# Kernel tuning notes

Measured on AMD Instinct MI355X. Metric: run time of the kernel, lower is better.

Reference implementation:

```python
import math, functools
import jax, jax.numpy as jnp
from jax import lax
import numpy as np

D_MODEL = 1024
BATCH = 4
SEQ = 4096
DEPTH = 4
DEC_BATCH = 8
DEC_SEQ = 64
PAST_LEN = 1024

CHUNK = 64
Q_BLOCK = 128
HEAD_DIM = 64
D_RWKV = D_MODEL // 2
N_RWKV_HEADS = D_RWKV // HEAD_DIM
LORA_DECAY = 64
LORA_ICLR = 64
N_DIFF_HEADS = D_MODEL // (4 * HEAD_DIM)
D_DIFF = N_DIFF_HEADS * 2 * HEAD_DIM
PLE_DIM = 256
NORM_EPS = 1e-6
GN_EPS = 64e-5
SUBLN_EPS = 1e-5
NEG_INF = -1e30
SHIFT_COLS = 3 * D_RWKV + LORA_DECAY + LORA_ICLR
RWKV_SIZES = (D_RWKV, D_RWKV, D_RWKV, LORA_DECAY, LORA_ICLR)
IN_SIZES = (SHIFT_COLS, D_RWKV, D_DIFF, D_DIFF, D_DIFF, D_DIFF, D_MODEL, D_MODEL)
IN_COLS = SHIFT_COLS + D_RWKV + 4 * D_DIFF + 2 * D_MODEL


def _split_points(sizes):
    return [int(s) for s in np.cumsum(sizes)[:-1]]


def rms_norm(x, g, eps=NORM_EPS):
    xf = x.astype(jnp.float32)
    y = xf * lax.rsqrt(jnp.mean(xf * xf, axis=-1, keepdims=True) + eps)
    return (y * g.astype(jnp.float32)).astype(x.dtype)


def head_group_norm(o, g, b):
    mu = jnp.mean(o, axis=-1, keepdims=True)
    var = jnp.mean(jnp.square(o - mu), axis=-1, keepdims=True)
    hn = o.shape[-2:]
    y = (o - mu) * lax.rsqrt(var + GN_EPS)
    y = y * g.astype(jnp.float32).reshape(hn) + b.astype(jnp.float32).reshape(hn)
    return y.reshape(o.shape[:-2] + (hn[0] * hn[1],))


def alibi_slopes():
    return jnp.asarray([2.0 ** (-8.0 * (h + 1) / N_DIFF_HEADS) for h in range(N_DIFF_HEADS)], dtype=jnp.float32)


def diff_attend(q, k, v, q_pos, k_pos, lam):
    s = jnp.einsum('bqhmd,bkhmd->bhmqk', q, k).astype(jnp.float32) * (HEAD_DIM ** -0.5)
    dist = jnp.abs(q_pos[:, None] - k_pos[None, :]).astype(jnp.float32)
    bias = -alibi_slopes()[:, None, None] * dist
    allowed = (k_pos[None, :] // CHUNK) <= (q_pos[:, None] // CHUNK)
    s = jnp.where(allowed, s + bias[:, None], NEG_INF)
    p = jax.nn.softmax(s, axis=-1)
    attn = p[:, :, 0] - lam * p[:, :, 1]
    return jnp.einsum('bhqk,bkhe->bqhe', attn.astype(v.dtype), v)


def prompt_attention(q, k, v, lam):
    b, t = q.shape[:2]
    nb = t // Q_BLOCK
    pos = jnp.arange(t, dtype=jnp.int32)
    qb = jnp.moveaxis(q.reshape((b, nb, Q_BLOCK) + q.shape[2:]), 1, 0)
    pb = pos.reshape(nb, Q_BLOCK)
    ob = lax.map(lambda blk: diff_attend(blk[0], k, v, blk[1], pos, lam), (qb, pb))
    return jnp.moveaxis(ob, 0, 1).reshape((b, t) + ob.shape[3:])


def sample_attention(q, k, v, lam, k_cache, v_cache):
    past, t = k_cache.shape[1], q.shape[1]
    k_all = jnp.concatenate([k_cache.astype(k.dtype), k], axis=1)
    v_all = jnp.concatenate([v_cache.astype(v.dtype), v], axis=1)
    k_pos = jnp.arange(past + t, dtype=jnp.int32)
    return diff_attend(q, k_all, v_all, k_pos[past:], k_pos, lam)


def wkv_scan(r, w, k, v, kk, a, s0):
    def step(S, inp):
        r_t, w_t, k_t, v_t, kk_t, a_t = inp
        S = (S * w_t[:, :, None, :]
             - jnp.einsum('bhvk,bhk->bhv', S, kk_t)[..., None] * (kk_t * a_t)[:, :, None, :]
             + v_t[..., :, None] * k_t[:, :, None, :])
        return S, jnp.einsum('bhvk,bhk->bhv', S, r_t)
    xs = tuple(jnp.moveaxis(u, 1, 0) for u in (r, w, k, v, kk, a))
    s_final, o = lax.scan(step, s0, xs)
    return jnp.moveaxis(o, 0, 1), s_final


def trunk_layer(x, p_emb, lp, layer_idx, shift_prev, wkv_prev, attend):
    b, t, _ = x.shape
    f32 = jnp.float32
    h = rms_norm(x, lp['norm_g'])
    z = h @ lp['w_in']
    z_shift, gate_r, q, k, v, gate_a, mg_r, mg_a = jnp.split(z, _split_points(IN_SIZES), axis=-1)

    z_prev = jnp.concatenate([shift_prev[:, None, :].astype(z.dtype), z_shift[:, :-1]], axis=1)
    zs = z_shift + (z_prev - z_shift) * lp['shift_mu']
    r_, k_, v_, wd, ad = jnp.split(zs, _split_points(RWKV_SIZES), axis=-1)
    w_log = -jax.nn.softplus(-(lp['decay_w0'] + jnp.tanh(wd) @ lp['decay_w2']).astype(f32)) - 0.5
    decay = jnp.exp(-jnp.exp(w_log))
    a = jax.nn.sigmoid((lp['iclr_a0'] + ad @ lp['iclr_a2']).astype(f32))

    def heads(u):
        return u.astype(f32).reshape(b, t, N_RWKV_HEADS, HEAD_DIM)

    kk = heads(k_ * lp['k_k'])
    kk = kk / jnp.maximum(jnp.sqrt(jnp.sum(kk * kk, axis=-1, keepdims=True)), 1e-12)
    kf = k_.astype(f32) * (1.0 + (a - 1.0) * lp['k_a'].astype(f32))
    rh, kh, vh, ah = heads(r_), heads(kf), heads(v_), heads(a)
    o_r, wkv_new = wkv_scan(rh, heads(decay), kh, vh, kk, ah, wkv_prev.astype(f32))
    bonus = jnp.sum(rh * kh * lp['r_k'].astype(f32), axis=-1, keepdims=True) * vh
    o_r = head_group_norm(o_r, lp['lnx_g'], lp['lnx_b']) + bonus.reshape(b, t, D_RWKV)
    o_r = o_r.astype(x.dtype) * jax.nn.silu(gate_r)

    qh = rms_norm(q.reshape(b, t, N_DIFF_HEADS, 2, HEAD_DIM), lp['q_norm_g'])
    kh_a = rms_norm(k.reshape(b, t, N_DIFF_HEADS, 2, HEAD_DIM), lp['k_norm_g'])
    vh_a = v.reshape(b, t, N_DIFF_HEADS, 2 * HEAD_DIM)
    lam_init = 0.8 - 0.6 * math.exp(-0.3 * layer_idx)
    lam = (jnp.exp(jnp.sum(lp['lambda_q1'].astype(f32) * lp['lambda_k1'].astype(f32)))
           - jnp.exp(jnp.sum(lp['lambda_q2'].astype(f32) * lp['lambda_k2'].astype(f32))) + lam_init)
    o_a = attend(qh, kh_a, vh_a, lam)
    o_a = rms_norm(o_a, lp['subln_g'], SUBLN_EPS) * (1.0 - lam_init)
    o_a = o_a.reshape(b, t, D_DIFF) * jax.nn.silu(gate_a)

    u = jax.nn.sigmoid(mg_r) * (o_r @ lp['w_br_r']) + jax.nn.sigmoid(mg_a) * (o_a @ lp['w_br_a'])
    x = x + u @ lp['w_out']
    e = p_emb @ lp['ple_w']
    x = x + e * jax.nn.sigmoid(rms_norm(x, lp['ple_norm_g']) @ lp['ple_gate_w'])
    return x, kh_a, vh_a, wkv_new.astype(x.dtype), z_shift[:, -1]


def setup_inputs(seed: int = 0) -> dict:
    key = jax.random.key(seed)
    ks = iter(jax.random.split(key, 48))
    f32 = jnp.float32

    def nrm(shape, scale):
        return jax.random.normal(next(ks), shape, f32) * scale

    L = DEPTH
    return {
        'x_prompt': nrm((BATCH, SEQ, D_MODEL), 1.0),
        'x_sample': nrm((DEC_BATCH, DEC_SEQ, D_MODEL), 1.0),
        'p_prompt': nrm((DEPTH, BATCH, SEQ, PLE_DIM), 1.0),
        'p_sample': nrm((DEPTH, DEC_BATCH, DEC_SEQ, PLE_DIM), 1.0),
        'cache_k': nrm((L, DEC_BATCH, PAST_LEN, N_DIFF_HEADS, 2, HEAD_DIM), 1.0),
        'cache_v': nrm((L, DEC_BATCH, PAST_LEN, N_DIFF_HEADS, 2 * HEAD_DIM), 1.0),
        'state_wkv': nrm((L, DEC_BATCH, N_RWKV_HEADS, HEAD_DIM, HEAD_DIM), 0.5),
        'state_shift': nrm((L, DEC_BATCH, SHIFT_COLS), 1.0),
        'norm_g': 1.0 + nrm((L, D_MODEL), 0.02),
        'w_in': nrm((L, D_MODEL, IN_COLS), D_MODEL ** -0.5),
        'shift_mu': jax.random.uniform(next(ks), (L, SHIFT_COLS), f32),
        'decay_w0': jax.random.uniform(next(ks), (L, D_RWKV), f32, -3.0, 0.0),
        'decay_w2': nrm((L, LORA_DECAY, D_RWKV), 0.5 * LORA_DECAY ** -0.5),
        'iclr_a0': nrm((L, D_RWKV), 0.5),
        'iclr_a2': nrm((L, LORA_ICLR, D_RWKV), 0.5 * LORA_ICLR ** -0.5),
        'k_k': 0.85 + nrm((L, D_RWKV), 0.05),
        'k_a': 1.0 + nrm((L, D_RWKV), 0.05),
        'r_k': nrm((L, N_RWKV_HEADS, HEAD_DIM), 0.1),
        'lnx_g': 1.0 + nrm((L, D_RWKV), 0.02),
        'lnx_b': nrm((L, D_RWKV), 0.02),
        'q_norm_g': 1.0 + nrm((L, HEAD_DIM), 0.02),
        'k_norm_g': 1.0 + nrm((L, HEAD_DIM), 0.02),
        'lambda_q1': nrm((L, HEAD_DIM), 0.1),
        'lambda_k1': nrm((L, HEAD_DIM), 0.1),
        'lambda_q2': nrm((L, HEAD_DIM), 0.1),
        'lambda_k2': nrm((L, HEAD_DIM), 0.1),
        'subln_g': 1.0 + nrm((L, 2 * HEAD_DIM), 0.02),
        'w_br_r': nrm((L, D_RWKV, D_MODEL), D_RWKV ** -0.5),
        'w_br_a': nrm((L, D_DIFF, D_MODEL), D_DIFF ** -0.5),
        'w_out': nrm((L, D_MODEL, D_MODEL), D_MODEL ** -0.5),
        'ple_w': nrm((L, PLE_DIM, D_MODEL), 0.5 * PLE_DIM ** -0.5),
        'ple_gate_w': nrm((L, D_MODEL, D_MODEL), D_MODEL ** -0.5),
        'ple_norm_g': 1.0 + nrm((L, D_MODEL), 0.02),
    }


def reference(x_prompt, x_sample, p_prompt, p_sample, cache_k, cache_v, state_wkv, state_shift,
              norm_g, w_in, shift_mu, decay_w0, decay_w2, iclr_a0, iclr_a2, k_k, k_a, r_k,
              lnx_g, lnx_b, q_norm_g, k_norm_g, lambda_q1, lambda_k1, lambda_q2, lambda_k2,
              subln_g, w_br_r, w_br_a, w_out, ple_w, ple_gate_w, ple_norm_g):
    y_p, y_s = x_prompt, x_sample
    kp_l, vp_l, wp_l, sp_l, ks_l, vs_l, ws_l, ss_l = [], [], [], [], [], [], [], []
    b_p = x_prompt.shape[0]
    for i in range(DEPTH):
        lp = dict(norm_g=norm_g[i], w_in=w_in[i], shift_mu=shift_mu[i], decay_w0=decay_w0[i],
                  decay_w2=decay_w2[i], iclr_a0=iclr_a0[i], iclr_a2=iclr_a2[i], k_k=k_k[i],
                  k_a=k_a[i], r_k=r_k[i], lnx_g=lnx_g[i], lnx_b=lnx_b[i], q_norm_g=q_norm_g[i],
                  k_norm_g=k_norm_g[i], lambda_q1=lambda_q1[i], lambda_k1=lambda_k1[i],
                  lambda_q2=lambda_q2[i], lambda_k2=lambda_k2[i], subln_g=subln_g[i],
                  w_br_r=w_br_r[i], w_br_a=w_br_a[i], w_out=w_out[i], ple_w=ple_w[i],
                  ple_gate_w=ple_gate_w[i], ple_norm_g=ple_norm_g[i])
        zero_shift = jnp.zeros((b_p, SHIFT_COLS), x_prompt.dtype)
        zero_wkv = jnp.zeros((b_p, N_RWKV_HEADS, HEAD_DIM, HEAD_DIM), jnp.float32)
        y_p, kp, vp, wp, sp = trunk_layer(y_p, p_prompt[i], lp, i, zero_shift, zero_wkv, prompt_attention)
        att_s = functools.partial(sample_attention, k_cache=cache_k[i], v_cache=cache_v[i])
        y_s, ks_, vs_, ws_, ss_ = trunk_layer(y_s, p_sample[i], lp, i, state_shift[i], state_wkv[i], att_s)
        kp_l.append(kp); vp_l.append(vp); wp_l.append(wp); sp_l.append(sp)
        ks_l.append(ks_); vs_l.append(vs_); ws_l.append(ws_); ss_l.append(ss_)
    return (y_p, y_s, jnp.stack(kp_l), jnp.stack(vp_l), jnp.stack(wp_l), jnp.stack(sp_l),
            jnp.stack(ks_l), jnp.stack(vs_l), jnp.stack(ws_l), jnp.stack(ss_l))
```

## Files before the change

### kernel.hip

```cpp
#include <hip/hip_runtime.h>
#include <hip/hip_cooperative_groups.h>
#include <stdint.h>
#include <stdio.h>
namespace cg = cooperative_groups;

#ifndef MEGA
#define MEGA 1
#endif

typedef unsigned short bf16_t;
typedef short bf16x8 __attribute__((ext_vector_type(8)));
typedef short s16x4 __attribute__((ext_vector_type(4)));
typedef float f32x4 __attribute__((ext_vector_type(4)));
typedef float f32x2 __attribute__((ext_vector_type(2)));
typedef float f32x16 __attribute__((ext_vector_type(16)));
typedef unsigned u32x4 __attribute__((ext_vector_type(4)));
typedef unsigned u32x2 __attribute__((ext_vector_type(2)));
typedef __bf16 bfv2 __attribute__((ext_vector_type(2)));

#define DI __device__ __forceinline__
#define XCD_BAR_WORDS 3456
DI int tid_() { int t = threadIdx.x; asm volatile("" : "+v"(t)); return t; }

constexpr int DM = 1024, MP = 16384, MS = 512, MT = 16896, NZ = 6272, NL = 4;
constexpr int C_GR = 1664, C_Q = 2176, C_K = 2688, C_V = 3200, C_GA = 3712, C_MR = 4224, C_MA = 5248;
constexpr int SHC = 1664;
constexpr size_t O_YP = 0, O_YS = 16777216, O_KP = 17301504, O_VP = 50855936, O_WP = 84410368, O_SP = 84934656,
                 O_KS = 84961280, O_VS = 86009856, O_WS = 87058432, O_SS = 88107008;

struct Params {
  const float *xp, *xs, *pp, *ps, *ck, *cv, *swkv, *sshift;
  const float *norm_g, *w_in, *shift_mu, *decay_w0, *decay_w2, *iclr_a0, *iclr_a2, *k_k, *k_a, *r_k, *lnx_g, *lnx_b,
      *qng, *kng, *lq1, *lk1, *lq2, *lk2, *subln_g, *w_br_r, *w_br_a, *w_out, *ple_w, *ple_gate_w, *ple_norm_g;
  float* out;
  bf16_t *wt_in, *wt_brr, *wt_bra, *wt_out, *wt_ple, *wt_gate, *w2t, *a2t;
  bf16_t *hn, *z, *vtp, *vts, *kc, *vct, *o_r, *o_a;
  bf16_t *cPT, *cG, *cRT, *cOI, *cBA;
  unsigned* bar;
};

DI unsigned pk2(float a, float b) { f32x2 v = {a, b}; bfv2 r = __builtin_convertvector(v, bfv2); return __builtin_bit_cast(unsigned, r); }
DI float bf_lo(unsigned u) { return __uint_as_float(u << 16); }
DI float bf_hi(unsigned u) { return __uint_as_float(u & 0xffff0000u); }
DI float bf1(bf16_t u) { return __uint_as_float(((unsigned)u) << 16); }
DI float sigmoidf_(float x) { return __builtin_amdgcn_rcpf(1.0f + __expf(-x)); }
DI float siluf_(float x) { return x * __builtin_amdgcn_rcpf(1.0f + __expf(-x)); }

DI void tr_tile(const float* __restrict__ src, int ld_src, bf16_t* __restrict__ dst, int ld_dst, float* sm) {
  const int tid = tid_();
  const int r = tid >> 4, c4 = (tid & 15) * 4;
#pragma unroll
  for (int i = 0; i < 4; ++i) {
    const int row = r + 16 * i;
    f32x4 v = *(const f32x4*)(src + (size_t)row * ld_src + c4);
    sm[row * 65 + c4 + 0] = v[0]; sm[row * 65 + c4 + 1] = v[1]; sm[row * 65 + c4 + 2] = v[2]; sm[row * 65 + c4 + 3] = v[3];
  }
  __syncthreads();
  const int n = tid >> 2, ks = (tid & 3) * 16;
  u32x4 o0, o1;
  o0[0] = pk2(sm[(ks + 0) * 65 + n], sm[(ks + 1) * 65 + n]);   o0[1] = pk2(sm[(ks + 2) * 65 + n], sm[(ks + 3) * 65 + n]);
  o0[2] = pk2(sm[(ks + 4) * 65 + n], sm[(ks + 5) * 65 + n]);   o0[3] = pk2(sm[(ks + 6) * 65 + n], sm[(ks + 7) * 65 + n]);
  o1[0] = pk2(sm[(ks + 8) * 65 + n], sm[(ks + 9) * 65 + n]);   o1[1] = pk2(sm[(ks + 10) * 65 + n], sm[(ks + 11) * 65 + n]);
  o1[2] = pk2(sm[(ks + 12) * 65 + n], sm[(ks + 13) * 65 + n]); o1[3] = pk2(sm[(ks + 14) * 65 + n], sm[(ks + 15) * 65 + n]);
  *(u32x4*)(dst + (size_t)n * ld_dst + ks) = o0;
  *(u32x4*)(dst + (size_t)n * ld_dst + ks + 8) = o1;
  __syncthreads();
}

constexpr int WCONV_TILES = 1568 + 128 + 128 + 256 + 64 + 256 + 8 + 8;
DI void wconv_tile(const Params& p, int l, int t, float* sm) {
  const float* src; bf16_t* dst; int K, N;
  if (t < 1568) { src = p.w_in + (size_t)l * 1024 * NZ; dst = p.wt_in; K = 1024; N = NZ; }
  else if ((t -= 1568) < 128) { src = p.w_br_r + (size_t)l * 512 * 1024; dst = p.wt_brr; K = 512; N = 1024; }
  else if ((t -= 128) < 128) { src = p.w_br_a + (size_t)l * 512 * 1024; dst = p.wt_bra; K = 512; N = 1024; }
  else if ((t -= 128) < 256) { src = p.w_out + (size_t)l * 1024 * 1024; dst = p.wt_out; K = 1024; N = 1024; }
  else if ((t -= 256) < 64) { src = p.ple_w + (size_t)l * 256 * 1024; dst = p.wt_ple; K = 256; N = 1024; }
  else if ((t -= 64) < 256) { src = p.ple_gate_w + (size_t)l * 1024 * 1024; dst = p.wt_gate; K = 1024; N = 1024; }
  else if ((t -= 256) < 8) { src = p.decay_w2 + (size_t)l * 64 * 512; dst = p.w2t; K = 64; N = 512; }
  else { t -= 8; src = p.iclr_a2 + (size_t)l * 64 * 512; dst = p.a2t; K = 64; N = 512; }
  const int ntn = N / 64; const int tk = t / ntn, tn = t % ntn;
  tr_tile(src + (size_t)(tk * 64) * N + tn * 64, N, dst + (size_t)(tn * 64) * K + tk * 64, K, sm);
}

DI const float* x_row(const Params& p, int l, int r) {
  if (l == 0) return r < MP ? p.xp + (size_t)r * DM : p.xs + (size_t)(r - MP) * DM;
  return p.out + (size_t)r * DM;
}
DI void phase_norm(const Params& p, int l, bool first, char* lds) {
  const int tid = tid_(), wave = __builtin_amdgcn_readfirstlane(tid >> 6), lane = tid & 63;
  const float* g = (first ? p.norm_g : p.ple_norm_g) + l * DM;
  const int n_norm = MT / 8;
  const int n_items = n_norm + (first ? 2048 + WCONV_TILES : 0);
  for (int it = blockIdx.x; it < n_items; it += gridDim.x) {
    if (it < n_norm) {
      const int r0 = it * 8 + wave * 2;
      f32x4 v[2][4]; float ss[2] = {0.f, 0.f};
#pragma unroll
      for (int k = 0; k < 2; ++k) {
        const float* x = first ? x_row(p, l, r0 + k) : p.out + (size_t)(r0 + k) * DM;
#pragma unroll
        for (int i = 0; i < 4; ++i) v[k][i] = *(const f32x4*)(x + lane * 4 + 256 * i);
      }
      f32x4 gv[4];
#pragma unroll
      for (int i = 0; i < 4; ++i) gv[i] = *(const f32x4*)(g + lane * 4 + 256 * i);
#pragma unroll
      for (int k = 0; k < 2; ++k) {
#pragma unroll
        for (int i = 0; i < 4; ++i) ss[k] += v[k][i][0] * v[k][i][0] + v[k][i][1] * v[k][i][1] + v[k][i][2] * v[k][i][2] + v[k][i][3] * v[k][i][3];
#pragma unroll
        for (int o = 32; o >= 1; o >>= 1) ss[k] += __shfl_xor(ss[k], o);
        const float rstd = rsqrtf(ss[k] * (1.0f / 1024.0f) + 1e-6f);
#pragma unroll
        for (int i = 0; i < 4; ++i) {
          u32x2 o; o[0] = pk2(v[k][i][0] * rstd * gv[i][0], v[k][i][1] * rstd * gv[i][1]); o[1] = pk2(v[k][i][2] * rstd * gv[i][2], v[k][i][3] * rstd * gv[i][3]);
          *(u32x2*)(p.hn + (size_t)(r0 + k) * DM + lane * 4 + 256 * i) = o;
        }
      }
    } else if (it < n_norm + 1024) {
      const int c = it - n_norm;
      const float* src = p.ck + (size_t)l * 8 * 1024 * 512 + (size_t)c * 4096 + tid * 16;
      bf16_t* dst = p.kc + (size_t)c * 4096 + tid * 16;
      f32x4 a0 = *(const f32x4*)(src), a1 = *(const f32x4*)(src + 4), a2 = *(const f32x4*)(src + 8), a3 = *(const f32x4*)(src + 12);
      u32x4 o0, o1;
      o0[0] = pk2(a0[0], a0[1]); o0[1] = pk2(a0[2], a0[3]); o0[2] = pk2(a1[0], a1[1]); o0[3] = pk2(a1[2], a1[3]);
      o1[0] = pk2(a2[0], a2[1]); o1[1] = pk2(a2[2], a2[3]); o1[2] = pk2(a3[0], a3[1]); o1[3] = pk2(a3[2], a3[3]);
      *(u32x4*)dst = o0; *(u32x4*)(dst + 8) = o1;
    } else if (it >= n_norm + 2048) {
      wconv_tile(p, l, it - n_norm - 2048, (float*)lds);
    } else {
      const int c = it - n_norm - 1024;
      const int bh = c >> 5, tt = c & 31; const int b = bh >> 2, h = bh & 3; const int tk = tt >> 1, tn = tt & 1;
      const float* src = p.cv + (size_t)l * 8 * 1024 * 512 + ((size_t)(b * 1024 + tk * 64)) * 512 + h * 128 + tn * 64;
      bf16_t* dst = p.vct + ((size_t)(bh * 128 + tn * 64)) * 1024 + tk * 64;
      tr_tile(src, 512, dst, 1024, (float*)lds);
    }
  }
}

constexpr int GLD = 72;
template <bool A_F32>
DI void gemm_core(f32x4 (&acc)[4][4], const void* Ap, int lda, const bf16_t* Bp, int ldb, int K, char* lds) {
  bf16_t* As = (bf16_t*)lds;
  bf16_t* Bs = (bf16_t*)(lds + 2 * 128 * GLD * 2);
  const int tid = tid_(), wave = __builtin_amdgcn_readfirstlane(tid >> 6), lane = tid & 63;
  const int wm = wave >> 1, wn = wave & 1, l15 = lane & 15, quad = lane >> 4;
  const int nk = K / 64;
  u32x4 ra[4], rb[4];
  auto gload = [&](int kt) {
#pragma unroll
    for (int i = 0; i < 4; ++i) {
      const int c = tid + 256 * i; const int row = c >> 3, c8 = (c & 7) * 8;
      if (!A_F32) ra[i] = *(const u32x4*)((const bf16_t*)Ap + (size_t)row * lda + kt * 64 + c8);
      rb[i] = *(const u32x4*)(Bp + (size_t)row * ldb + kt * 64 + c8);
    }
  };
  auto sstore = [&](int buf, int kt) {
#pragma unroll
    for (int i = 0; i < 4; ++i) {
      const int c = tid + 256 * i; const int row = c >> 3, c8 = (c & 7) * 8;
      if (A_F32) {
        const float* a = (const float*)Ap + (size_t)row * lda + kt * 64 + c8;
        const f32x4 v0 = *(const f32x4*)a, v1 = *(const f32x4*)(a + 4);
        u32x4 t; t[0] = pk2(v0[0], v0[1]); t[1] = pk2(v0[2], v0[3]); t[2] = pk2(v1[0], v1[1]); t[3] = pk2(v1[2], v1[3]);
        *(u32x4*)(As + (buf * 128 + row) * GLD + c8) = t;
      } else {
        *(u32x4*)(As + (buf * 128 + row) * GLD + c8) = ra[i];
      }
      *(u32x4*)(Bs + (buf * 128 + row) * GLD + c8) = rb[i];
    }
// ... 78 lines not shown
  __builtin_amdgcn_s_barrier();
  asm volatile("" ::: "memory");
}
DI void zero_acc(f32x4 (&acc)[4][4]) {
#pragma unroll
  for (int i = 0; i < 4; ++i)
#pragma unroll
    for (int j = 0; j < 4; ++j) acc[i][j] = (f32x4){0.f, 0.f, 0.f, 0.f};
}

DI int xcd_tile(int r, int T) {
  const int x = blockIdx.x & 7, j = blockIdx.x >> 3, nb = gridDim.x >> 3;
  if (j >= nb) return -1;
  const int start = (int)(((long)x * T) / 8), end = (int)(((long)(x + 1) * T) / 8);
  const int g = start + r * nb + j;
  return g < end ? g : -1;
}
DI void tile_decode(int g, int nM, int nN, int& mt, int& nt) {
  const int per = 8 * nN; const int grp = g / per, idx = g - grp * per; const int gm0 = grp * 8;
  const int gsz = (nM - gm0) < 8 ? (nM - gm0) : 8;
  nt = idx / gsz; mt = gm0 + (idx - nt * gsz);
}
DI void phase_gemm_in(const Params& p, int l, char* lds) {
  const int tid = tid_(), wave = __builtin_amdgcn_readfirstlane(tid >> 6), lane = tid & 63;
  const int wm = wave >> 1, wn = wave & 1, l15 = lane & 15, quad = lane >> 4;
  const bf16_t* Wt = p.wt_in;
  const int NTN = 49, NTM = 132;
  for (int r = 0;; ++r) {
    const int g = xcd_tile(r, NTN * NTM); if (g < 0) break;
    int mt, nt; tile_decode(g, NTM, NTN, mt, nt);
    f32x4 acc[4][4]; zero_acc(acc);
    gemm_dma(acc, p.hn + (size_t)mt * 128 * DM, DM, Wt + (size_t)nt * 128 * DM, DM, DM, lds);
    const int colb = nt * 128 + wn * 64 + quad * 4;
    int kind;
    if (nt < 13) kind = 0; else if (nt < 17) kind = 1; else if (nt < 21) kind = 2; else if (nt < 25) kind = 3; else if (nt < 29) kind = 4; else if (nt < 33) kind = 1; else kind = 5;
#pragma unroll
    for (int mi = 0; mi < 4; ++mi) {
      const int R = mt * 128 + wm * 64 + mi * 16 + l15;
      const bool isp = R < MP; const int rs = R - MP;
      bf16_t* zrow = p.z + (size_t)R * NZ;
      if (kind == 0) {
        const bool last = isp ? ((R & 4095) == 4095) : ((rs & 63) == 63);
        float* so = isp ? p.out + O_SP + (size_t)(l * 4 + (R >> 12)) * SHC : p.out + O_SS + (size_t)(l * 8 + (rs >> 6)) * SHC;
#pragma unroll
        for (int ni = 0; ni < 4; ++ni) {
          const int c = colb + ni * 16; const f32x4 v = acc[mi][ni];
          u32x2 o; o[0] = pk2(v[0], v[1]); o[1] = pk2(v[2], v[3]); *(u32x2*)(zrow + c) = o;
          if (last) *(f32x4*)(so + c) = v;
        }
      } else if (kind == 1 || kind == 5) {
#pragma unroll
        for (int ni = 0; ni < 4; ++ni) {
          const int c = colb + ni * 16; f32x4 v = acc[mi][ni];
#pragma unroll
          for (int e = 0; e < 4; ++e) v[e] = (kind == 1) ? siluf_(v[e]) : sigmoidf_(v[e]);
          u32x2 o; o[0] = pk2(v[0], v[1]); o[1] = pk2(v[2], v[3]); *(u32x2*)(zrow + c) = o;
        }
      } else if (kind == 2 || kind == 3) {
        float ss = 0.f;
#pragma unroll
        for (int ni = 0; ni < 4; ++ni) { const f32x4 v = acc[mi][ni]; ss += v[0] * v[0] + v[1] * v[1] + v[2] * v[2] + v[3] * v[3]; }
        ss += __shfl_xor(ss, 16); ss += __shfl_xor(ss, 32);
        const float rstd = rsqrtf(ss * (1.0f / 64.0f) + 1e-6f);
        const float* g = (kind == 2 ? p.qng : p.kng) + l * 64;
        float* ko = isp ? p.out + O_KP + ((size_t)l * MP + R) * 512 : p.out + O_KS + ((size_t)l * MS + rs) * 512;
#pragma unroll
        for (int ni = 0; ni < 4; ++ni) {
          const int c = colb + ni * 16; const int d = ni * 16 + quad * 4;
          const f32x4 gv = *(const f32x4*)(g + d); f32x4 v = acc[mi][ni];
#pragma unroll
          for (int e = 0; e < 4; ++e) v[e] = v[e] * rstd * gv[e];
          u32x2 o; o[0] = pk2(v[0], v[1]); o[1] = pk2(v[2], v[3]); *(u32x2*)(zrow + c) = o;
          if (kind == 3) *(f32x4*)(ko + (c - C_K)) = v;
        }
      } else {
        float* vo = isp ? p.out + O_VP + ((size_t)l * MP + R) * 512 : p.out + O_VS + ((size_t)l * MS + rs) * 512;
#pragma unroll
        for (int ni = 0; ni < 4; ++ni) {
          const int cv = colb + ni * 16 - C_V; const f32x4 v = acc[mi][ni];
          *(f32x4*)(vo + cv) = v;
          const int h = cv >> 7, vd = cv & 127;
          if (isp) {
            bf16_t* vt = p.vtp + ((size_t)(((R >> 12) * 4 + h) * 128 + vd)) * 4096 + (R & 4095);
#pragma unroll
            for (int e = 0; e < 4; ++e) vt[(size_t)e * 4096] = (bf16_t)(pk2(v[e], 0.f) & 0xffff);
          } else {
            bf16_t* vt = p.vts + ((size_t)(((rs >> 6) * 4 + h) * 128 + vd)) * 64 + (rs & 63);
#pragma unroll
            for (int e = 0; e < 4; ++e) vt[(size_t)e * 64] = (bf16_t)(pk2(v[e], 0.f) & 0xffff);
          }
        }
      }
    }
  }
}

constexpr int NCH_P = 4096, NCH = 4224;
constexpr int XLD = 40;
DI f32x4 mm16(const bf16_t* Xrow, int ldx, const bf16_t* Yrow, int ldy, int ksteps, f32x4 acc, int l15, int quad) {
  for (int ks = 0; ks < ksteps; ++ks) {
    const bf16x8 a = *(const bf16x8*)(Xrow + l15 * ldx + ks * 32 + quad * 8);
    const bf16x8 b = *(const bf16x8*)(Yrow + l15 * ldy + ks * 32 + quad * 8);
    acc = __builtin_amdgcn_mfma_f32_16x16x32_bf16(a, b, acc, 0, 0, 0);
  }
  return acc;
}
DI void chunk_item(const Params& p, int l, int item, char* lds) {
  const int tid = tid_(), wave = __builtin_amdgcn_readfirstlane(tid >> 6), lane = tid & 63, l15 = lane & 15, quad = lane >> 4;
  const bool isp = item < NCH_P;
  int bh, c;
  if (isp) { bh = item >> 7; c = item & 127; } else { const int j = item - NCH_P; bh = j >> 1; c = j & 1; }
  const int b = bh >> 3, h = bh & 7;
  const int t0 = c * 32; const int row0 = (isp ? b * 4096 : MP + b * 64) + t0;
  float* s_r = (float*)lds;
  float* s_kf = s_r + 2048;
  float* s_v = s_kf + 2048;
  float* s_w = s_v + 2048;
  float* s_kk = s_w + 2048;
  float* s_bb = s_kk + 2048;
  bf16_t* s_wd = (bf16_t*)(lds + 49152);
  bf16_t* s_ad = (bf16_t*)(lds + 53760);
  float* s_bonus = (float*)(lds + 58368);
  float* s_wl = (float*)(lds + 58880);
  float* s_rhs = (float*)lds;
  bf16_t* s_A = (bf16_t*)lds;
  bf16_t* s_Bm = (bf16_t*)(lds + 4608);
  bf16_t* s_Kp = (bf16_t*)(lds + 9216);
// ... 362 lines not shown
      sm += __shfl_xor(sm, 16); sm += __shfl_xor(sm, 32);
      const float mean = sm * (1.0f / 64.0f);
      float vr = 0.f;
#pragma unroll
      for (int vt = 0; vt < 4; ++vt)
#pragma unroll
        for (int e = 0; e < 4; ++e) { const float d = ao[vt][e] - mean; vr += d * d; }
      vr += __shfl_xor(vr, 16); vr += __shfl_xor(vr, 32);
      const float rstd = rsqrtf(vr * (1.0f / 64.0f) + 64e-5f);
#pragma unroll
      for (int vt = 0; vt < 4; ++vt) {
        const int vv = vt * 16 + quad * 4;
        const f32x4 g4 = lgv[vt];
        const float y0 = ((ao[vt][0] - mean) * rstd * g4[0] + bf_lo(s.ba[vt][0])) * bf_lo(s.gt[vt][0]);
        const float y1 = ((ao[vt][1] - mean) * rstd * g4[1] + bf_hi(s.ba[vt][0])) * bf_hi(s.gt[vt][0]);
        const float y2 = ((ao[vt][2] - mean) * rstd * g4[2] + bf_lo(s.ba[vt][1])) * bf_lo(s.gt[vt][1]);
        const float y3 = ((ao[vt][3] - mean) * rstd * g4[3] + bf_hi(s.ba[vt][1])) * bf_hi(s.gt[vt][1]);
        u32x2 ov; ov[0] = pk2(y0, y1); ov[1] = pk2(y2, y3);
        *(u32x2*)(p.o_r + row * 512 + h * 64 + vv) = ov;
      }
      ldc(s, c + 3);
      asm volatile("s_waitcnt lgkmcnt(0)" ::: "memory"); __builtin_amdgcn_s_barrier(); asm volatile("" ::: "memory");
    };
    CS s0, s1, s2;
    ldc(s0, 0); ldc(s1, 1); ldc(s2, 2);
#pragma unroll 1
    for (int c = 0; c < nmain; c += 3) { step(s0, c); step(s1, c + 1); step(s2, c + 2); }
    step(s0, nmain); step(s1, nmain + 1);
  }
  __syncthreads();
}
DI void phase_chunk(const Params& p, int l, char* lds) {
  for (int it = blockIdx.x; it < NCH; it += gridDim.x) chunk_item(p, l, it, lds);
}

constexpr int ALD = 72;
DI void attn_item(const Params& p, int l, int item, char* lds) {
  const int tid = tid_(), wave = __builtin_amdgcn_readfirstlane(tid >> 6), lane = tid & 63;
  const int m = wave & 1, qh = wave >> 1, q = lane & 31, hh = lane >> 5;
  bf16_t* Ks = (bf16_t*)lds;
  bf16_t* Vs = Ks + 2 * 64 * ALD;
  float* xb = (float*)lds;
  bool samp; int b, h, nch, qrow0, qpos0;
  if (item < 32) { samp = true; b = item >> 2; h = item & 3; nch = 17; qrow0 = MP + b * 64; qpos0 = 1024; }
  else { samp = false; const int a = item - 32; const int qc = 63 - (a >> 4); const int bh = a & 15; b = bh >> 2; h = bh & 3; nch = qc + 1; qrow0 = b * 4096 + qc * 64; qpos0 = qc * 64; }
  bf16x8 qf[4];
  {
    const bf16_t* qp = p.z + (size_t)(qrow0 + qh * 32 + q) * NZ + C_Q + h * 128 + m * 64;
#pragma unroll
    for (int ks = 0; ks < 4; ++ks) qf[ks] = *(const bf16x8*)(qp + ks * 16 + hh * 8);
  }
  const float slope = exp2f(-2.0f * (float)(h + 1));
  const float LOG2E = 1.4426950408889634f;
  const float c1 = 0.125f * LOG2E, sl2 = slope * LOG2E;
  const float qposf = (float)(qpos0 + qh * 32 + q);
  f32x16 O[4];
#pragma unroll
  for (int i = 0; i < 4; ++i)
#pragma unroll
    for (int e = 0; e < 16; ++e) O[i][e] = 0.f;
  float mrun = -1e30f, lrun = 0.f;
  u32x4 rk[4], rv[4];
  auto gload = [&](int j) {
    const bf16_t* kb; size_t kld; const bf16_t* vb; size_t vld;
    if (!samp) { kb = p.z + (size_t)(b * 4096 + j * 64) * NZ + C_K + h * 128; kld = NZ; vb = p.vtp + (size_t)((b * 4 + h) * 128) * 4096 + j * 64; vld = 4096; }
    else if (j < 16) { kb = p.kc + (size_t)(b * 1024 + j * 64) * 512 + h * 128; kld = 512; vb = p.vct + (size_t)((b * 4 + h) * 128) * 1024 + j * 64; vld = 1024; }
// ... 162 lines not shown
        pk[mi][ni][1] = pk2(bf_lo(g1[1]) * v1[2], bf_hi(g1[1]) * v1[3]);
      }
    }
    zero_acc(a1);
    gemm_dma(a1, p.o_a + (size_t)mt * 128 * 512, 512, p.wt_bra + (size_t)nt * 128 * 512, 512, 512, lds);
#pragma unroll
    for (int mi = 0; mi < 4; ++mi) {
      const int R = mt * 128 + wm * 64 + mi * 16 + l15;
#pragma unroll
      for (int ni = 0; ni < 4; ++ni) {
        const int c = nt * 128 + wn * 64 + ni * 16 + quad * 4;
        const u32x2 g2 = *(const u32x2*)(p.z + (size_t)R * NZ + C_MA + c);
        const f32x4 v2 = a1[mi][ni]; const u32x2 u1 = pk[mi][ni];
        u32x2 o;
        o[0] = pk2(bf_lo(u1[0]) + bf_lo(g2[0]) * v2[0], bf_hi(u1[0]) + bf_hi(g2[0]) * v2[1]);
        o[1] = pk2(bf_lo(u1[1]) + bf_lo(g2[1]) * v2[2], bf_hi(u1[1]) + bf_hi(g2[1]) * v2[3]);
        *(u32x2*)(p.hn + (size_t)R * DM + c) = o;
      }
    }
  }
}
DI void phase_out(const Params& p, int l, char* lds) {
  const int tid = tid_(), wave = __builtin_amdgcn_readfirstlane(tid >> 6), lane = tid & 63;
  const int wm = wave >> 1, wn = wave & 1, l15 = lane & 15, quad = lane >> 4;
  for (int r = 0;; ++r) {
    const int g = xcd_tile(r, 132 * 8); if (g < 0) break;
    int mt, nt; tile_decode(g, 132, 8, mt, nt);
    f32x4 acc[4][4]; zero_acc(acc);
    gemm_dma(acc, p.hn + (size_t)mt * 128 * DM, DM, p.wt_out + (size_t)nt * 128 * DM, DM, DM, lds);
#pragma unroll
    for (int mi = 0; mi < 4; ++mi) {
      const int R = mt * 128 + wm * 64 + mi * 16 + l15;
      const float* xr = x_row(p, l, R);
#pragma unroll
      for (int ni = 0; ni < 4; ++ni) {
        const int c = nt * 128 + wn * 64 + ni * 16 + quad * 4;
        const f32x4 xv = *(const f32x4*)(xr + c);
        *(f32x4*)(p.out + (size_t)R * DM + c) = xv + acc[mi][ni];
      }
    }
  }
}
DI void phase_ple(const Params& p, int l, char* lds) {
  const int tid = tid_(), wave = __builtin_amdgcn_readfirstlane(tid >> 6), lane = tid & 63;
  const int wm = wave >> 1, wn = wave & 1, l15 = lane & 15, quad = lane >> 4;
  for (int r = 0;; ++r) {
    const int g = xcd_tile(r, 132 * 8); if (g < 0) break;
    int mt, nt; tile_decode(g, 132, 8, mt, nt);
    f32x4 a1[4][4]; zero_acc(a1);
    gemm_dma(a1, p.hn + (size_t)mt * 128 * DM, DM, p.wt_gate + (size_t)nt * 128 * DM, DM, DM, lds);
    u32x2 pk[4][4];
#pragma unroll
    for (int mi = 0; mi < 4; ++mi)
#pragma unroll
      for (int ni = 0; ni < 4; ++ni) { const f32x4 v = a1[mi][ni]; pk[mi][ni][0] = pk2(sigmoidf_(v[0]), sigmoidf_(v[1])); pk[mi][ni][1] = pk2(sigmoidf_(v[2]), sigmoidf_(v[3])); }
    zero_acc(a1);
    const int r0 = mt * 128;
    const float* pa = r0 < MP ? p.pp + ((size_t)l * MP + r0) * 256 : p.ps + ((size_t)l * MS + (r0 - MP)) * 256;
    gemm_core<true>(a1, pa, 256, p.wt_ple + (size_t)nt * 128 * 256, 256, 256, lds);
#pragma unroll
    for (int mi = 0; mi < 4; ++mi) {
      const int R = mt * 128 + wm * 64 + mi * 16 + l15;
#pragma unroll
      for (int ni = 0; ni < 4; ++ni) {
        const int c = nt * 128 + wn * 64 + ni * 16 + quad * 4;
        float* xo = p.out + (size_t)R * DM + c;
        const f32x4 xv = *(const f32x4*)xo; const f32x4 e = a1[mi][ni]; const u32x2 g = pk[mi][ni];
        f32x4 o;
        o[0] = xv[0] + e[0] * bf_lo(g[0]); o[1] = xv[1] + e[1] * bf_hi(g[0]);
        o[2] = xv[2] + e[2] * bf_lo(g[1]); o[3] = xv[3] + e[3] * bf_hi(g[1]);
        *(f32x4*)xo = o;
      }
    }
  }
}


#define XB_TMO      128
#define XB_XCNT(j)  (256  + 64 * (j))
#define XB_XSUB(j)  (1280 + 64 * (j))
#define XB_XGEN(j)  (2304 + 64 * (j))
#define XB_TOP      3328
#define XB_TOPGEN   3392
#define XB_SPIN_CAP (1u << 18)
#define LAS __attribute__((address_space(3)))
DI unsigned xb_ld(unsigned* p)              { return __hip_atomic_load(p, __ATOMIC_RELAXED, __HIP_MEMORY_SCOPE_AGENT); }
DI unsigned xb_add(unsigned* p, unsigned v) { return __hip_atomic_fetch_add(p, v, __ATOMIC_RELAXED, __HIP_MEMORY_SCOPE_AGENT); }
DI unsigned xb_xcc_id() { return (unsigned)__builtin_amdgcn_s_getreg((3 << 11) | 20) & 0xFu; }
#define XB_SPIN(cond, bar) do { unsigned _sp = 0; while (cond) { __builtin_amdgcn_s_sleep(1); \
    if ((++_sp & 255u) == 0u) { if (xb_ld(&(bar)[XB_TMO])) break; if (_sp > XB_SPIN_CAP) { atomicAdd(&(bar)[XB_TMO], 1u); break; } } } } while (0)
struct XcdBarrier { unsigned* bar; unsigned x; volatile LAS unsigned* st; };
DI XcdBarrier xcd_barrier_post(unsigned* bar, volatile LAS unsigned* st) {
  XcdBarrier b; b.bar = bar; b.x = xb_xcc_id(); b.st = st;
  if (threadIdx.x == 0) (void)xb_add(&bar[XB_XCNT(b.x)], 1u);
  return b;
}
DI void xcd_barrier_complete(unsigned* bar, unsigned x, unsigned& nloc, unsigned& nx) {
  const unsigned G = gridDim.x * gridDim.y * gridDim.z;
  unsigned sum, cnt, mine, sp = 0u;
  for (;;) {
    sum = 0u; cnt = 0u; mine = 0u;
#pragma unroll
    for (unsigned j = 0; j < 16; ++j) { const unsigned c = xb_ld(&bar[XB_XCNT(j)]); sum += c; cnt += (c > 0u) ? 1u : 0u; mine = (j == x) ? c : mine; }
    if (sum == G) break;
    __builtin_amdgcn_s_sleep(1);
// ... 2 lines not shown
  nloc = mine > 0u ? mine : 1u; nx = cnt > 0u ? cnt : 1u;
}
DI void xcd_barrier(const XcdBarrier& b) {
  asm volatile("s_waitcnt vmcnt(0)" ::: "memory");
  __syncthreads();
  if (threadIdx.x == 0) {
    unsigned* bar = b.bar;
    __builtin_amdgcn_s_waitcnt(0);
    unsigned nloc = b.st[0], nx = b.st[1];
    if (nloc == 0u) { xcd_barrier_complete(bar, b.x, nloc, nx); b.st[0] = nloc; b.st[1] = nx; }
    const unsigned old = xb_add(&bar[XB_XSUB(b.x)], 1u);
    const unsigned gen = old / nloc;
    if (old + 1u == (gen + 1u) * nloc) {
      __builtin_amdgcn_fence(__ATOMIC_RELEASE, "agent");
      asm volatile("s_waitcnt vmcnt(0)" ::: "memory");
      const unsigned og = xb_add(&bar[XB_TOP], 1u);
      const unsigned tg = og / nx;
      if (og + 1u == (tg + 1u) * nx) xb_add(&bar[XB_TOPGEN], 1u);
      else XB_SPIN(xb_ld(&bar[XB_TOPGEN]) == tg, bar);
      __builtin_amdgcn_fence(__ATOMIC_ACQUIRE, "agent");
      xb_add(&bar[XB_XGEN(b.x)], 1u);
      asm volatile("s_waitcnt vmcnt(0)" ::: "memory");
    } else {
      XB_SPIN(xb_ld(&bar[XB_XGEN(b.x)]) == gen, bar);
      __builtin_amdgcn_fence(__ATOMIC_ACQUIRE, "agent");
      asm volatile("s_waitcnt vmcnt(0)" ::: "memory");
    }
  }
  __syncthreads();
}
constexpr int LDS_BYTES = 73728;
DI void run_phase(const Params& p, int ph, int l, char* lds) {
  switch (ph) {
    case 1: phase_norm(p, l, true, lds); break;
    case 2: phase_gemm_in(p, l, lds); break;
    case 3: phase_mix(p, l, lds); break;
    case 4: phase_merge(p, l, lds); break;
    case 5: phase_out(p, l, lds); break;
    case 6: phase_norm(p, l, false, lds); break;
    case 7: phase_ple(p, l, lds); break;
    case 8: phase_chunk(p, l, lds); break;
  }
}

#if MEGA
__global__ void __launch_bounds__(256, 2) k_mega(Params p) {
  __shared__ __attribute__((aligned(16))) char lds[LDS_BYTES];
  __shared__ uint4 xb_words;
  cg::grid_group grid = cg::this_grid();
  if (threadIdx.x == 0) xb_words = make_uint4(0u, 0u, 0u, 0u);
  __syncthreads();
  const XcdBarrier xb = xcd_barrier_post(p.bar, (volatile LAS unsigned*)&xb_words);
#pragma unroll 1
  for (int l = 0; l < NL; ++l) {
    phase_norm(p, l, true, lds);
    if (l == 0) grid.sync(); else xcd_barrier(xb);
    phase_gemm_in(p, l, lds); xcd_barrier(xb);
    phase_chunk(p, l, lds); xcd_barrier(xb);
    phase_mix(p, l, lds); xcd_barrier(xb);
    phase_merge(p, l, lds); xcd_barrier(xb);
    phase_out(p, l, lds); xcd_barrier(xb);
    phase_norm(p, l, false, lds); xcd_barrier(xb);
    phase_ple(p, l, lds); if (l + 1 < NL) xcd_barrier(xb);
  }
}
#else
template <int PH>
__global__ void __launch_bounds__(256, 2) k_phase(Params p, int l) {
  __shared__ __attribute__((aligned(16))) char lds[LDS_BYTES];
  run_phase(p, PH, l, lds);
}
#endif

extern "C" void kernel_launch(void* const* d_in, const int* in_sizes, int n_in, void* d_out, int out_size, void* d_ws, size_t ws_size,
                              hipStream_t stream) {
  Params p{};
  const float** pf = (const float**)&p;
  for (int i = 0; i < 33; ++i) pf[i] = (const float*)d_in[i];
  p.out = (float*)d_out;
  char* w = (char*)d_ws; size_t off = 0;
  auto take = [&](size_t bytes) { char* r = w + off; off += (bytes + 255) & ~(size_t)255; return (bf16_t*)r; };
  p.bar = (unsigned*)take((size_t)(XCD_BAR_WORDS + 64 * NL) * 4);
  p.wt_in = take((size_t)NZ * 1024 * 2);
  p.wt_brr = take((size_t)1024 * 512 * 2);
  p.wt_bra = take((size_t)1024 * 512 * 2);
  p.wt_out = take((size_t)1024 * 1024 * 2);
  p.wt_ple = take((size_t)1024 * 256 * 2);
  p.wt_gate = take((size_t)1024 * 1024 * 2);
  p.w2t = take((size_t)512 * 64 * 2);
  p.a2t = take((size_t)512 * 64 * 2);
  p.z = take((size_t)MT * NZ * 2);
  p.vtp = take((size_t)16 * 128 * 4096 * 2);
  p.vts = take((size_t)32 * 128 * 64 * 2);
  p.kc = take((size_t)8 * 1024 * 512 * 2);
  p.vct = take((size_t)32 * 128 * 1024 * 2);
  p.o_r = take((size_t)MT * 512 * 2);
  p.o_a = take((size_t)MT * 512 * 2);
  p.hn = take((size_t)MT * DM * 2);
  p.cPT = p.hn;
  p.cG = take((size_t)NCH * 4096 * 2);
  p.cRT = take((size_t)NCH * 2048 * 2);
  p.cOI = take((size_t)NCH * 2048 * 2);
  p.cBA = take((size_t)NCH * 2048 * 2);
  if (off > ws_size) { fprintf(stderr, "workspace too small: need %zu have %zu\n", off, ws_size); return; }
#if MEGA
  hipMemsetAsync(p.bar, 0, (size_t)(XCD_BAR_WORDS + 64 * NL) * 4, stream);
  static int grid_blocks = 0;
  if (!grid_blocks) {
    int dev = 0, cus = 0, per_cu = 0;
    hipGetDevice(&dev);
    hipDeviceGetAttribute(&cus, hipDeviceAttributeMultiprocessorCount, dev);
    hipOccupancyMaxActiveBlocksPerMultiprocessor(&per_cu, k_mega, 256, 0);
    if (per_cu > 2) per_cu = 2;
    grid_blocks = cus * per_cu;
// ... 19 lines not shown
```

Before: 4.465 ms.

## Fold RMSNorm into GEMM epilogues with deferred row scaling and atomic sum-of-squares

Removes the standalone norm phases and their grid barriers. The out and ple epilogues now write gamma-scaled bf16 activations and atomically accumulate per-row sums of squares. The consuming GEMMs apply rsqrt(ss) as a row scale to the accumulator. Weight conversion and KV-cache conversion for the next layer move into the tails of the ple and gemm_in phases. The trade-offs are atomics, extra scratch buffers that must be zeroed at the right points, and a changed rounding order because the pre-normalised value is rounded to bf16 before the scale is applied. Layer 0 sets ss1 to a constant so the normalised input gives rstd≈1, and ss1 is zeroed in phase_chunk.

```diff
diff --git a/kernel.hip b/kernel.hip
--- a/kernel.hip
+++ b/kernel.hip
@@ -37,6 +37,7 @@
   bf16_t *hn, *z, *vtp, *vts, *kc, *vct, *o_r, *o_a;
   bf16_t *cPT, *cG, *cRT, *cOI, *cBA;
   unsigned* bar;
+  float *ss1, *ss2;
 };
 
 DI unsigned pk2(float a, float b) { f32x2 v = {a, b}; bfv2 r = __builtin_convertvector(v, bfv2); return __builtin_bit_cast(unsigned, r); }
@@ -86,18 +87,36 @@
   if (l == 0) return r < MP ? p.xp + (size_t)r * DM : p.xs + (size_t)(r - MP) * DM;
   return p.out + (size_t)r * DM;
 }
-DI void phase_norm(const Params& p, int l, bool first, char* lds) {
+DI void cache_item(const Params& p, int l, int c, char* lds) {
+  const int tid = tid_();
+  if (c < 1024) {
+    const float* src = p.ck + (size_t)l * 8 * 1024 * 512 + (size_t)c * 4096 + tid * 16;
+    bf16_t* dst = p.kc + (size_t)c * 4096 + tid * 16;
+    f32x4 a0 = *(const f32x4*)(src), a1 = *(const f32x4*)(src + 4), a2 = *(const f32x4*)(src + 8), a3 = *(const f32x4*)(src + 12);
+    u32x4 o0, o1;
+    o0[0] = pk2(a0[0], a0[1]); o0[1] = pk2(a0[2], a0[3]); o0[2] = pk2(a1[0], a1[1]); o0[3] = pk2(a1[2], a1[3]);
+    o1[0] = pk2(a2[0], a2[1]); o1[1] = pk2(a2[2], a2[3]); o1[2] = pk2(a3[0], a3[1]); o1[3] = pk2(a3[2], a3[3]);
+    *(u32x4*)dst = o0; *(u32x4*)(dst + 8) = o1;
+  } else {
+    c -= 1024;
+    const int bh = c >> 5, tt = c & 31; const int b = bh >> 2, h = bh & 3; const int tk = tt >> 1, tn = tt & 1;
+    const float* src = p.cv + (size_t)l * 8 * 1024 * 512 + ((size_t)(b * 1024 + tk * 64)) * 512 + h * 128 + tn * 64;
+    bf16_t* dst = p.vct + ((size_t)(bh * 128 + tn * 64)) * 1024 + tk * 64;
+    tr_tile(src, 512, dst, 1024, (float*)lds);
+  }
+}
+DI void phase_norm0(const Params& p, char* lds) {
   const int tid = tid_(), wave = __builtin_amdgcn_readfirstlane(tid >> 6), lane = tid & 63;
-  const float* g = (first ? p.norm_g : p.ple_norm_g) + l * DM;
+  const float* g = p.norm_g;
   const int n_norm = MT / 8;
-  const int n_items = n_norm + (first ? 2048 + WCONV_TILES : 0);
+  const int n_items = n_norm + 2048 + WCONV_TILES;
   for (int it = blockIdx.x; it < n_items; it += gridDim.x) {
     if (it < n_norm) {
       const int r0 = it * 8 + wave * 2;
       f32x4 v[2][4]; float ss[2] = {0.f, 0.f};
 #pragma unroll
       for (int k = 0; k < 2; ++k) {
-        const float* x = first ? x_row(p, l, r0 + k) : p.out + (size_t)(r0 + k) * DM;
+        const float* x = x_row(p, 0, r0 + k);
 #pragma unroll
         for (int i = 0; i < 4; ++i) v[k][i] = *(const f32x4*)(x + lane * 4 + 256 * i);
       }
@@ -116,26 +135,17 @@
           u32x2 o; o[0] = pk2(v[k][i][0] * rstd * gv[i][0], v[k][i][1] * rstd * gv[i][1]); o[1] = pk2(v[k][i][2] * rstd * gv[i][2], v[k][i][3] * rstd * gv[i][3]);
           *(u32x2*)(p.hn + (size_t)(r0 + k) * DM + lane * 4 + 256 * i) = o;
         }
-      }
-    } else if (it < n_norm + 1024) {
-      const int c = it - n_norm;
-      const float* src = p.ck + (size_t)l * 8 * 1024 * 512 + (size_t)c * 4096 + tid * 16;
-      bf16_t* dst = p.kc + (size_t)c * 4096 + tid * 16;
-      f32x4 a0 = *(const f32x4*)(src), a1 = *(const f32x4*)(src + 4), a2 = *(const f32x4*)(src + 8), a3 = *(const f32x4*)(src + 12);
-      u32x4 o0, o1;
-      o0[0] = pk2(a0[0], a0[1]); o0[1] = pk2(a0[2], a0[3]); o0[2] = pk2(a1[0], a1[1]); o0[3] = pk2(a1[2], a1[3]);
-      o1[0] = pk2(a2[0], a2[1]); o1[1] = pk2(a2[2], a2[3]); o1[2] = pk2(a3[0], a3[1]); o1[3] = pk2(a3[2], a3[3]);
-      *(u32x4*)dst = o0; *(u32x4*)(dst + 8) = o1;
-    } else if (it >= n_norm + 2048) {
-      wconv_tile(p, l, it - n_norm - 2048, (float*)lds);
+        if (lane == 0) p.ss1[r0 + k] = 1024.0f * (1.0f - 1e-6f);
+      }
+    } else if (it < n_norm + 2048) {
+      cache_item(p, 0, it - n_norm, lds);
     } else {
-      const int c = it - n_norm - 1024;
-      const int bh = c >> 5, tt = c & 31; const int b = bh >> 2, h = bh & 3; const int tk = tt >> 1, tn = tt & 1;
-      const float* src = p.cv + (size_t)l * 8 * 1024 * 512 + ((size_t)(b * 1024 + tk * 64)) * 512 + h * 128 + tn * 64;
-      bf16_t* dst = p.vct + ((size_t)(bh * 128 + tn * 64)) * 1024 + tk * 64;
-      tr_tile(src, 512, dst, 1024, (float*)lds);
-    }
-  }
+      wconv_tile(p, 0, it - n_norm - 2048, (float*)lds);
+    }
+  }
+}
+DI void zero_f32(float* a, int n) {
+  for (int i = blockIdx.x * 256 + (int)threadIdx.x; i < n; i += gridDim.x * 256) a[i] = 0.f;
 }
 
 constexpr int GLD = 72;
@@ -280,6 +290,14 @@
     f32x4 acc[4][4]; zero_acc(acc);
     gemm_dma(acc, p.hn + (size_t)mt * 128 * DM, DM, Wt + (size_t)nt * 128 * DM, DM, DM, lds);
     const int colb = nt * 128 + wn * 64 + quad * 4;
+    {
+#pragma unroll
+      for (int mi = 0; mi < 4; ++mi) {
+        const float rs = rsqrtf(p.ss1[mt * 128 + wm * 64 + mi * 16 + l15] * (1.0f / 1024.0f) + 1e-6f);
+#pragma unroll
+        for (int ni = 0; ni < 4; ++ni) acc[mi][ni] = acc[mi][ni] * rs;
+      }
+    }
     int kind;
     if (nt < 13) kind = 0; else if (nt < 17) kind = 1; else if (nt < 21) kind = 2; else if (nt < 25) kind = 3; else if (nt < 29) kind = 4; else if (nt < 33) kind = 1; else kind = 5;
 #pragma unroll
@@ -341,6 +359,8 @@
       }
     }
   }
+  zero_f32(p.ss2, MT);
+  if (l > 0) for (int it = blockIdx.x; it < 320; it += gridDim.x) wconv_tile(p, l, 2080 + it, (float*)lds);
 }
 
 constexpr int NCH_P = 4096, NCH = 4224;
@@ -769,6 +789,7 @@
 }
 DI void phase_chunk(const Params& p, int l, char* lds) {
   for (int it = blockIdx.x; it < NCH; it += gridDim.x) chunk_item(p, l, it, lds);
+  zero_f32(p.ss1, MT);
 }
 
 constexpr int ALD = 72;
@@ -997,12 +1018,22 @@
     for (int mi = 0; mi < 4; ++mi) {
       const int R = mt * 128 + wm * 64 + mi * 16 + l15;
       const float* xr = x_row(p, l, R);
+      const float* g2 = p.ple_norm_g + l * DM;
+      bf16_t* xb = p.o_r + (size_t)R * DM;
+      float sq = 0.f;
 #pragma unroll
       for (int ni = 0; ni < 4; ++ni) {
         const int c = nt * 128 + wn * 64 + ni * 16 + quad * 4;
         const f32x4 xv = *(const f32x4*)(xr + c);
-        *(f32x4*)(p.out + (size_t)R * DM + c) = xv + acc[mi][ni];
-      }
+        const f32x4 x1 = xv + acc[mi][ni];
+        *(f32x4*)(p.out + (size_t)R * DM + c) = x1;
+        const f32x4 gv = *(const f32x4*)(g2 + c);
+        u32x2 o; o[0] = pk2(x1[0] * gv[0], x1[1] * gv[1]); o[1] = pk2(x1[2] * gv[2], x1[3] * gv[3]);
+        *(u32x2*)(xb + c) = o;
+        sq += x1[0] * x1[0] + x1[1] * x1[1] + x1[2] * x1[2] + x1[3] * x1[3];
+      }
+      sq += __shfl_xor(sq, 16); sq += __shfl_xor(sq, 32);
+      if (quad == 0) atomicAdd(p.ss2 + R, sq);
     }
   }
 }
@@ -1013,12 +1044,14 @@
     const int g = xcd_tile(r, 132 * 8); if (g < 0) break;
     int mt, nt; tile_decode(g, 132, 8, mt, nt);
     f32x4 a1[4][4]; zero_acc(a1);
-    gemm_dma(a1, p.hn + (size_t)mt * 128 * DM, DM, p.wt_gate + (size_t)nt * 128 * DM, DM, DM, lds);
+    gemm_dma(a1, p.o_r + (size_t)mt * 128 * DM, DM, p.wt_gate + (size_t)nt * 128 * DM, DM, DM, lds);
     u32x2 pk[4][4];
 #pragma unroll
-    for (int mi = 0; mi < 4; ++mi)
-#pragma unroll
-      for (int ni = 0; ni < 4; ++ni) { const f32x4 v = a1[mi][ni]; pk[mi][ni][0] = pk2(sigmoidf_(v[0]), sigmoidf_(v[1])); pk[mi][ni][1] = pk2(sigmoidf_(v[2]), sigmoidf_(v[3])); }
+    for (int mi = 0; mi < 4; ++mi) {
+      const float rs = rsqrtf(p.ss2[mt * 128 + wm * 64 + mi * 16 + l15] * (1.0f / 1024.0f) + 1e-6f);
+#pragma unroll
+      for (int ni = 0; ni < 4; ++ni) { const f32x4 v = a1[mi][ni] * rs; pk[mi][ni][0] = pk2(sigmoidf_(v[0]), sigmoidf_(v[1])); pk[mi][ni][1] = pk2(sigmoidf_(v[2]), sigmoidf_(v[3])); }
+    }
     zero_acc(a1);
     const int r0 = mt * 128;
     const float* pa = r0 < MP ? p.pp + ((size_t)l * MP + r0) * 256 : p.ps + ((size_t)l * MS + (r0 - MP)) * 256;
@@ -1026,6 +1059,7 @@
 #pragma unroll
     for (int mi = 0; mi < 4; ++mi) {
       const int R = mt * 128 + wm * 64 + mi * 16 + l15;
+      float sq = 0.f;
 #pragma unroll
       for (int ni = 0; ni < 4; ++ni) {
         const int c = nt * 128 + wn * 64 + ni * 16 + quad * 4;
@@ -1035,7 +1069,24 @@
         o[0] = xv[0] + e[0] * bf_lo(g[0]); o[1] = xv[1] + e[1] * bf_hi(g[0]);
         o[2] = xv[2] + e[2] * bf_lo(g[1]); o[3] = xv[3] + e[3] * bf_hi(g[1]);
         *(f32x4*)xo = o;
-      }
+        if (l + 1 < NL) {
+          const f32x4 gn = *(const f32x4*)(p.norm_g + (l + 1) * DM + c);
+          u32x2 hv; hv[0] = pk2(o[0] * gn[0], o[1] * gn[1]); hv[1] = pk2(o[2] * gn[2], o[3] * gn[3]);
+          *(u32x2*)(p.hn + (size_t)R * DM + c) = hv;
+          sq += o[0] * o[0] + o[1] * o[1] + o[2] * o[2] + o[3] * o[3];
+        }
+      }
+      if (l + 1 < NL) {
+        sq += __shfl_xor(sq, 16); sq += __shfl_xor(sq, 32);
+        if (quad == 0) atomicAdd(p.ss1 + R, sq);
+      }
+    }
+  }
+  if (l + 1 < NL) {
+    for (int it = blockIdx.x; it < 2080 + 16 + 2048; it += gridDim.x) {
+      if (it < 2080) wconv_tile(p, l + 1, it, (float*)lds);
+      else if (it < 2096) wconv_tile(p, l + 1, 2400 + (it - 2080), (float*)lds);
+      else cache_item(p, l + 1, it - 2096, lds);
     }
   }
 }
@@ -1104,12 +1155,12 @@
 constexpr int LDS_BYTES = 73728;
 DI void run_phase(const Params& p, int ph, int l, char* lds) {
   switch (ph) {
-    case 1: phase_norm(p, l, true, lds); break;
+    case 1: phase_norm0(p, lds); break;
     case 2: phase_gemm_in(p, l, lds); break;
     case 3: phase_mix(p, l, lds); break;
     case 4: phase_merge(p, l, lds); break;
     case 5: phase_out(p, l, lds); break;
-    case 6: phase_norm(p, l, false, lds); break;
+    case 6: break;
     case 7: phase_ple(p, l, lds); break;
     case 8: phase_chunk(p, l, lds); break;
   }
@@ -1123,16 +1174,15 @@
   if (threadIdx.x == 0) xb_words = make_uint4(0u, 0u, 0u, 0u);
   __syncthreads();
   const XcdBarrier xb = xcd_barrier_post(p.bar, (volatile LAS unsigned*)&xb_words);
+  phase_norm0(p, lds);
+  grid.sync();
 #pragma unroll 1
   for (int l = 0; l < NL; ++l) {
-    phase_norm(p, l, true, lds);
-    if (l == 0) grid.sync(); else xcd_barrier(xb);
     phase_gemm_in(p, l, lds); xcd_barrier(xb);
     phase_chunk(p, l, lds); xcd_barrier(xb);
     phase_mix(p, l, lds); xcd_barrier(xb);
     phase_merge(p, l, lds); xcd_barrier(xb);
     phase_out(p, l, lds); xcd_barrier(xb);
-    phase_norm(p, l, false, lds); xcd_barrier(xb);
     phase_ple(p, l, lds); if (l + 1 < NL) xcd_barrier(xb);
   }
 }
@@ -1152,6 +1202,7 @@
   p.out = (float*)d_out;
   char* w = (char*)d_ws; size_t off = 0;
   auto take = [&](size_t bytes) { char* r = w + off; off += (bytes + 255) & ~(size_t)255; return (bf16_t*)r; };
+  p.ss1 = (float*)take((size_t)MT * 4); p.ss2 = (float*)take((size_t)MT * 4);
   p.bar = (unsigned*)take((size_t)(XCD_BAR_WORDS + 64 * NL) * 4);
   p.wt_in = take((size_t)NZ * 1024 * 2);
   p.wt_brr = take((size_t)1024 * 512 * 2);
```

New measurement: 4.429 ms. About the same (-0.8%).
